# Optimization experiments

Measured on AMD Instinct MI355X. Metric: run time of the kernel, lower is better.

## Reference

```python
import math
import jax
import jax.numpy as jnp
from jax import lax
import numpy as np

D_MODEL = 1024
BATCH = 8
SEQ = 8192
DEPTH = 2

GRID_W = 64
HEAD_DIM = 64
N_BRANCH = 4
BRANCH_W = 512
A_HEADS = 4
A_QK_W = A_HEADS * 2 * HEAD_DIM
A_V_W = A_HEADS * 2 * HEAD_DIM
B_PATTERNS = ((128, 1), (512, 4), (2048, 16))
B_HEADS = 8
B_QBLOCK = 64
B_W = B_HEADS * HEAD_DIM
C_HEADS = 8
C_W = C_HEADS * HEAD_DIM
NA_KH = 8
NA_KW = 16
NA_COLBLOCK = 16
NA_COLSPAN = 32
D_HEADS = 8
D_KV_HEADS = 2
D_Q_W = D_HEADS * HEAD_DIM
D_KV_W = D_KV_HEADS * HEAD_DIM
ROPE_THETA = 10000.0
Q_BLOCK = 128
D_FF = 4 * D_MODEL
GATE_W = N_BRANCH * D_MODEL
IN_W = 2 * A_QK_W + A_V_W + 3 * B_W * 3 + 3 * C_W + D_Q_W + 2 * D_KV_W + GATE_W
EPS = 1e-6
NEG_INF = -1e30
F32 = jnp.float32


def rms_norm(x, g):
    xf = x.astype(F32)
    y = xf * lax.rsqrt(jnp.mean(xf * xf, axis=-1, keepdims=True) + EPS)
    return (y * g.astype(F32)).astype(x.dtype)


def alibi_slopes(n):
    return jnp.asarray(np.array([2.0 ** (-8.0 * (i + 1) / n) for i in range(n)], dtype=np.float32))


def split_cols(x, sizes):
    points, acc = [], 0
    for s in sizes[:-1]:
        acc += s
        points.append(acc)
    return jnp.split(x, points, axis=-1)


def diff_attention(q, k, v, lam, subln_g, out_scale):
    B_, S, H = q.shape[:3]
    nb = S // Q_BLOCK
    slopes = alibi_slopes(H)
    pos = jnp.arange(S)
    scale = HEAD_DIM ** -0.5
    qb = q.reshape(B_, nb, Q_BLOCK, H, 2, HEAD_DIM).transpose(1, 0, 2, 3, 4, 5)

    def block(args):
        i, qi = args
        tq = i * Q_BLOCK + jnp.arange(Q_BLOCK)
        dist = jnp.abs(tq[:, None] - pos[None, :]).astype(F32)
        bias = -slopes[:, None, None] * dist[None]
        s = jnp.einsum('bqhcd,bshcd->bhcqs', qi, k, preferred_element_type=F32) * scale
        p = jax.nn.softmax(s + bias[None, :, None], axis=-1)
        a = p[:, :, 0] - lam * p[:, :, 1]
        return jnp.einsum('bhqs,bshe->bqhe', a.astype(v.dtype), v)

    o = lax.map(block, (jnp.arange(nb), qb))
    o = o.transpose(1, 0, 2, 3, 4).reshape(B_, S, H, 2 * HEAD_DIM)
    o = rms_norm(o, subln_g) * out_scale
    return o.reshape(B_, S, H * 2 * HEAD_DIM)


def dilated_pattern(q, k, v, dil, radius, slopes):
    B_, S, H, Dh = q.shape
    L = S // dil
    nb = -(-L // B_QBLOCK)
    Lp = nb * B_QBLOCK
    pad = Lp - L

    def to_sub(x):
        return x.reshape(B_, L, dil, H, Dh).transpose(0, 2, 1, 3, 4)

    qs = jnp.pad(to_sub(q), ((0, 0), (0, 0), (0, pad), (0, 0), (0, 0)))
    ks = jnp.pad(to_sub(k), ((0, 0), (0, 0), (radius, pad + radius), (0, 0), (0, 0)))
    vs = jnp.pad(to_sub(v), ((0, 0), (0, 0), (radius, pad + radius), (0, 0), (0, 0)))
    span = B_QBLOCK + 2 * radius
    kidx = jnp.arange(nb)[:, None] * B_QBLOCK + jnp.arange(span)[None, :]
    kb = ks[:, :, kidx]
    vb = vs[:, :, kidx]
    qb = qs.reshape(B_, dil, nb, B_QBLOCK, H, Dh)
    qpos = jnp.arange(Lp).reshape(nb, B_QBLOCK)
    kpos = kidx - radius
    rel = kpos[:, None, :] - qpos[:, :, None]
    valid = (jnp.abs(rel) <= radius) & (kpos[:, None, :] >= 0) & (kpos[:, None, :] < L)
    dist = (jnp.abs(rel) * dil).astype(F32)
    bias = -slopes[None, :, None, None] * dist[:, None]
    s = jnp.einsum('bjnqhd,bjnkhd->bjnhqk', qb, kb, preferred_element_type=F32) * (Dh ** -0.5) + bias
    s = jnp.where(valid[:, None], s, NEG_INF)
    m = jnp.max(s, axis=-1)
    p = jnp.exp(s - m[..., None])
    den = jnp.sum(p, axis=-1)
    o = jnp.einsum('bjnhqk,bjnkhd->bjnqhd', p.astype(v.dtype), vb, preferred_element_type=F32)
    o = o / den.transpose(0, 1, 2, 4, 3)[..., None]
    o = o.reshape(B_, dil, Lp, H, Dh)[:, :, :L].transpose(0, 2, 1, 3, 4).reshape(B_, S, H, Dh)

    def back(t):
        t = t.transpose(0, 1, 2, 4, 3).reshape(B_, dil, Lp, H)[:, :, :L]
        return t.transpose(0, 2, 1, 3).reshape(B_, S, H)

    return o, back(m), back(den)


def dilated_mixture(b_qkv):
    B_, S = b_qkv.shape[:2]
    slopes = alibi_slopes(B_HEADS)
    outs, ms, dens = [], [], []
    for g, (window, dil) in enumerate(B_PATTERNS):
        o, m, den = dilated_pattern(b_qkv[:, :, g, 0], b_qkv[:, :, g, 1], b_qkv[:, :, g, 2],
                                    dil, window // (2 * dil), slopes)
        outs.append(o)
        ms.append(m)
        dens.append(den)
    m_star = jnp.max(jnp.stack(ms), axis=0)
    ws = [d * jnp.exp(m - m_star) for d, m in zip(dens, ms)]
    num = ws[0][..., None] * outs[0]
    tot = ws[0]
    for w, o in zip(ws[1:], outs[1:]):
        num = num + w[..., None] * o
        tot = tot + w
    out = num / tot[..., None]
    return out.astype(b_qkv.dtype).reshape(B_, S, B_W)


def neighbourhood_attention(q, k, v, rpb):
    B_, S, H, Dh = q.shape
    rows = S // GRID_W
    kh = min(NA_KH, rows)
    ncb = GRID_W // NA_COLBLOCK
    K = kh * NA_COLSPAN
    qg = q.reshape(B_, rows, GRID_W, H, Dh)
    kg = k.reshape(B_, rows, GRID_W, H, Dh)
    vg = v.reshape(B_, rows, GRID_W, H, Dh)
    qcol = jnp.arange(GRID_W).reshape(ncb, NA_COLBLOCK)
    qstart = jnp.clip(qcol - NA_KW // 2, 0, GRID_W - NA_KW)
    kstart = jnp.clip(jnp.arange(ncb) * NA_COLBLOCK - NA_KW // 2, 0, GRID_W - NA_COLSPAN)
    kcol = kstart[:, None] + jnp.arange(NA_COLSPAN)[None, :]
    col_ok = (kcol[:, None, :] >= qstart[:, :, None]) & (kcol[:, None, :] < qstart[:, :, None] + NA_KW)
    mask = jnp.broadcast_to(col_ok[:, :, None, :], (ncb, NA_COLBLOCK, kh, NA_COLSPAN)).reshape(ncb, NA_COLBLOCK, K)
    col_idx = jnp.clip(kcol[:, None, :] - qcol[:, :, None] + NA_KW - 1, 0, 2 * NA_KW - 2)

    def row_fn(r):
        rs = jnp.clip(r - kh // 2, 0, rows - kh)
        kr = lax.dynamic_slice_in_dim(kg, rs, kh, axis=1)[:, :, kcol]
        vr = lax.dynamic_slice_in_dim(vg, rs, kh, axis=1)[:, :, kcol]
        kr = kr.transpose(0, 2, 1, 3, 4, 5).reshape(B_, ncb, K, H, Dh)
        vr = vr.transpose(0, 2, 1, 3, 4, 5).reshape(B_, ncb, K, H, Dh)
        qr = lax.dynamic_index_in_dim(qg, r, axis=1, keepdims=False).reshape(B_, ncb, NA_COLBLOCK, H, Dh)
        row_idx = rs + jnp.arange(kh) - r + NA_KH - 1
        bias = rpb[:, row_idx[None, None, :, None], col_idx[:, :, None, :]]
        bias = bias.reshape(H, ncb, NA_COLBLOCK, K).astype(F32)
        s = jnp.einsum('bcqhd,bckhd->bhcqk', qr, kr, preferred_element_type=F32) * (Dh ** -0.5) + bias[None]
        s = jnp.where(mask[None, None], s, NEG_INF)
        p = jax.nn.softmax(s, axis=-1)
        o = jnp.einsum('bhcqk,bckhd->bcqhd', p.astype(vr.dtype), vr)
        return o.reshape(B_, GRID_W, H, Dh)

    o = lax.map(row_fn, jnp.arange(rows))
    return o.transpose(1, 0, 2, 3, 4).reshape(B_, S, H * Dh)


def _rotate(x, pos):
    n = x.shape[-1] // 2
    inv = ROPE_THETA ** (-jnp.arange(n, dtype=F32) / n)
    ang = pos.astype(F32)[:, None] * inv[None, :]
    cos = jnp.cos(ang)[None, :, None, :]
    sin = jnp.sin(ang)[None, :, None, :]
    x1, x2 = x[..., :n], x[..., n:]
    return jnp.concatenate([x1 * cos - x2 * sin, x2 * cos + x1 * sin], axis=-1)


def axial_rope(x, row_pos, col_pos):
    xf = x.astype(F32)
    half = x.shape[-1] // 2
    out = jnp.concatenate([_rotate(xf[..., :half], row_pos), _rotate(xf[..., half:], col_pos)], axis=-1)
    return out.astype(x.dtype)


def gqa_attention(q, k, v):
    B_, S, Hq, Dh = q.shape
    Hkv = k.shape[2]
    rep = Hq // Hkv
    nb = S // Q_BLOCK
    qb = q.reshape(B_, nb, Q_BLOCK, Hkv, rep, Dh).transpose(1, 0, 2, 3, 4, 5)

    def block(qi):
        s = jnp.einsum('bqgrd,bsgd->bgrqs', qi, k, preferred_element_type=F32) * (Dh ** -0.5)
        p = jax.nn.softmax(s, axis=-1)
        return jnp.einsum('bgrqs,bsgd->bqgrd', p.astype(v.dtype), v)

    o = lax.map(block, qb)
    return o.transpose(1, 0, 2, 3, 4, 5).reshape(B_, S, Hq * Dh)


def setup_inputs(seed: int = 0) -> dict:
    key = jax.random.key(seed)
    ks = jax.random.split(key, 14)

    def nrm(k, shape, scale):
        return scale * jax.random.normal(k, shape, F32)

    return {
        'x': nrm(ks[0], (BATCH, SEQ, D_MODEL), 1.0),
        'norm_mix': 1.0 + nrm(ks[1], (DEPTH, D_MODEL), 0.05),
        'w_in': nrm(ks[2], (DEPTH, D_MODEL, IN_W), D_MODEL ** -0.5),
        'b_gate': nrm(ks[3], (DEPTH, GATE_W), 0.1),
        'diff_lambda': nrm(ks[4], (DEPTH, 4, HEAD_DIM), 0.1),
        'diff_subln': 1.0 + nrm(ks[5], (DEPTH, 2 * HEAD_DIM), 0.05),
        'na_rpb': nrm(ks[6], (DEPTH, C_HEADS, 2 * NA_KH - 1, 2 * NA_KW - 1), 0.1),
        'qk_norm': 1.0 + nrm(ks[7], (DEPTH, 2, HEAD_DIM), 0.05),
        'w_branch': nrm(ks[8], (DEPTH, N_BRANCH, BRANCH_W, D_MODEL), BRANCH_W ** -0.5),
        'w_out': nrm(ks[9], (DEPTH, D_MODEL, D_MODEL), D_MODEL ** -0.5),
        'norm_ffn': 1.0 + nrm(ks[10], (DEPTH, D_MODEL), 0.05),
        'w_ff1': nrm(ks[11], (DEPTH, D_MODEL, D_FF), D_MODEL ** -0.5),
        'w_ff2': nrm(ks[12], (DEPTH, D_FF, D_MODEL), D_FF ** -0.5),
        'norm_final': 1.0 + nrm(ks[13], (D_MODEL,), 0.05),
    }


def reference(x, norm_mix, w_in, b_gate, diff_lambda, diff_subln, na_rpb, qk_norm, w_branch, w_out,
              norm_ffn, w_ff1, w_ff2, norm_final):
    B_, S, _ = x.shape
    pos = jnp.arange(S)
    row_pos = pos // GRID_W
    col_pos = pos % GRID_W
    sizes = [A_QK_W, A_QK_W, A_V_W, len(B_PATTERNS) * 3 * B_W, C_W, C_W, C_W, D_Q_W, D_KV_W, D_KV_W, GATE_W]
    for l in range(DEPTH):
        h = rms_norm(x, norm_mix[l])
        proj = jnp.einsum('bsd,de->bse', h, w_in[l])
        a_q, a_k, a_v, b_qkv, c_q, c_k, c_v, d_q, d_k, d_v, gate = split_cols(proj, sizes)

        lamp = diff_lambda[l].astype(F32)
        lam_init = 0.8 - 0.6 * math.exp(-0.3 * l)
        lam = jnp.exp(jnp.sum(lamp[0] * lamp[1])) - jnp.exp(jnp.sum(lamp[2] * lamp[3])) + lam_init
        y_a = diff_attention(a_q.reshape(B_, S, A_HEADS, 2, HEAD_DIM), a_k.reshape(B_, S, A_HEADS, 2, HEAD_DIM),
                             a_v.reshape(B_, S, A_HEADS, 2 * HEAD_DIM), lam, diff_subln[l], 1.0 - lam_init)

        y_b = dilated_mixture(b_qkv.reshape(B_, S, len(B_PATTERNS), 3, B_HEADS, HEAD_DIM))

        y_c = neighbourhood_attention(c_q.reshape(B_, S, C_HEADS, HEAD_DIM), c_k.reshape(B_, S, C_HEADS, HEAD_DIM),
                                      c_v.reshape(B_, S, C_HEADS, HEAD_DIM), na_rpb[l])

        qd = axial_rope(rms_norm(d_q.reshape(B_, S, D_HEADS, HEAD_DIM), qk_norm[l, 0]), row_pos, col_pos)
        kd = axial_rope(rms_norm(d_k.reshape(B_, S, D_KV_HEADS, HEAD_DIM), qk_norm[l, 1]), row_pos, col_pos)
        y_d = gqa_attention(qd, kd, d_v.reshape(B_, S, D_KV_HEADS, HEAD_DIM))

# ... rest of the reference not shown
```

## Files before the change

kernel.hip:

```cpp
#include <hip/hip_runtime.h>
#include <hip/hip_cooperative_groups.h>
#include <hip/hip_bf16.h>
#include <cstdio>
#include <cstdint>
#include <cmath>
namespace cg = cooperative_groups;

constexpr int BATCH = 8, SEQ = 8192, DM = 1024, NTOK = BATCH * SEQ, INW = 12544, DFF = 4096, DEPTH = 2;
constexpr int GB = 2, TG = GB * SEQ, NGRP = BATCH / GB;
constexpr float EPS = 1e-6f;
constexpr float LOG2E = 1.4426950408889634f;
constexpr float C2 = 0.125f * LOG2E;
constexpr int COL_AQ = 0, COL_AK = 512, COL_AV = 1024, COL_B = 1536, COL_CQ = 6144, COL_CK = 6656, COL_CV = 7168, COL_DQ = 7680, COL_DK = 8192, COL_DV = 8320, COL_GATE = 8448;
constexpr size_t MiB = 1u << 20;
constexpr size_t WS_WIN = 0, WS_WBR = 49 * MiB, WS_WOUT = 57 * MiB, WS_W1 = 61 * MiB, WS_W2 = 77 * MiB, WS_STAT = 93 * MiB, WS_H = 96 * MiB, WS_ATMP = 128 * MiB,
                 WS_BTMP = 160 * MiB, WS_Y = 208 * MiB, WS_MERGED = 272 * MiB, WS_Z = 304 * MiB, WS_PROJ = 432 * MiB, WS_NRM = 824 * MiB, WS_BAR = 824 * MiB + 512 * 1024, WS_SSQM = 825 * MiB, WS_SSQF = 826 * MiB, WS_XB = 827 * MiB, WS_END = 955 * MiB;
constexpr int LDS_BYTES = 151552, TAB_OFF = 131072, MISC_OFF = 147072, SSQ_OFF = 147456;

#define LAS __attribute__((address_space(3)))
typedef unsigned short bf16_t;
typedef short bf16x8 __attribute__((ext_vector_type(8)));
typedef float f32x4 __attribute__((ext_vector_type(4)));
typedef unsigned u32x4 __attribute__((ext_vector_type(4)));
typedef unsigned u32x2 __attribute__((ext_vector_type(2)));
// ... 575 lines not shown
    KRD(GL, 1); GAPB(o[3] = __builtin_amdgcn_mfma_f32_32x32x16_bf16(PAF(0), FFR(9), o[3], 0, 0, 0), C1, 2);   FRD(12); \
    KRD(GL, 2); GAPB(o[2] = __builtin_amdgcn_mfma_f32_32x32x16_bf16(PAF(1), FFR(10), o[2], 0, 0, 0), C1, 4);  FRD(13); \
    KRD(GL, 3); GAPB(o[3] = __builtin_amdgcn_mfma_f32_32x32x16_bf16(PAF(1), FFR(11), o[3], 0, 0, 0), C1, 6);  FRD(14); \
    GAPB(o[2] = __builtin_amdgcn_mfma_f32_32x32x16_bf16(PAF(2), FFR(12), o[2], 0, 0, 0), C1, 8);  FRD(15); \
    GAPB(o[3] = __builtin_amdgcn_mfma_f32_32x32x16_bf16(PAF(2), FFR(13), o[3], 0, 0, 0), C1, 10); \
    GAPB(o[2] = __builtin_amdgcn_mfma_f32_32x32x16_bf16(PAF(3), FFR(14), o[2], 0, 0, 0), C1, 12); \
    GAPB(o[3] = __builtin_amdgcn_mfma_f32_32x32x16_bf16(PAF(3), FFR(15), o[3], 0, 0, 0), C1, 14); \
    } while (0)
  int t = 1;
  for (; t + 5 < NT; t += 2) {
    STEP(pB0, pB1, pA0, pA1, t, true, true, true);     WAIT_BAR(3); RESC(); ROT();
    STEP(pA0, pA1, pB0, pB1, t + 1, true, true, true); WAIT_BAR(3); RESC(); ROT();
  }
  #define ENDW(tt) do { if ((tt) + 3 < NT) { WAIT_BAR(3); } else if ((tt) + 2 < NT) { WAIT_BAR(2); } else { WAIT_BAR(0); } } while (0)
  for (; t + 1 < NT; t += 2) {
    STEP(pB0, pB1, pA0, pA1, t, (t + 3 < NT), (t + 1 < NT), (t + 1 < NT));         ENDW(t);     RESC(); ROT();
    STEP(pA0, pA1, pB0, pB1, t + 1, (t + 4 < NT), (t + 2 < NT), (t + 2 < NT));     ENDW(t + 1); RESC(); ROT();
  }
  STEP(pB0, pB1, pA0, pA1, NT - 1, false, false, false); RESC();
  { float sacc = pB0[0] + pB0[1]; _Pragma("unroll") for (int r = 2; r < 16; ++r) sacc += pB0[r]; _Pragma("unroll") for (int r = 0; r < 16; ++r) sacc += pB1[r]; l_reg += sacc;
    pw0 = (u32x4){PKW(pB0, 0), PKW(pB0, 2), PKW(pB0, 4), PKW(pB0, 6)}; pw1 = (u32x4){PKW(pB0, 8), PKW(pB0, 10), PKW(pB0, 12), PKW(pB0, 14)}; pw2 = (u32x4){PKW(pB1, 0), PKW(pB1, 2), PKW(pB1, 4), PKW(pB1, 6)}; pw3 = (u32x4){PKW(pB1, 8), PKW(pB1, 10), PKW(pB1, 12), PKW(pB1, 14)};
    SBAR(); pv(o, vb0 + 2 * sl_cur, PAF(0), PAF(1), PAF(2), PAF(3)); pv(o + 2, vb0 + 2 * sl_cur + 8192, PAF(0), PAF(1), PAF(2), PAF(3)); }
  #undef PKW
  #undef PAF
  #undef VFR
  #undef WFR
  #undef PIN
  #undef MX3
  #undef GAPA
  #undef GAPB
  #undef EX
  #undef VRD
  #undef FOFF
  #undef FRD
  #undef FFR
  #undef KRD
  #undef STEP
  #undef ENDW
  { auto rr = __builtin_amdgcn_permlane32_swap(__float_as_uint(l_reg), __float_as_uint(l_reg), false, false); l_reg = __uint_as_float(rr[0]) + __uint_as_float(rr[1]); }
  if (hi == 0) wsf[32 + r32] = l_reg; asm volatile("s_waitcnt lgkmcnt(0)" ::: "memory");
  float rli[16];
  #pragma unroll
  for (int r = 0; r < 16; ++r) rli[r] = __builtin_amdgcn_rcpf(wsf[32 + crow(r, hi)]);
  bf16* Ow = A_.O + (wid * QBLK) * A_.os;
  { bf16* stg = (bf16*)(shm + L8_QO) + wid * 2048;
    #pragma unroll
    for (int hv = 0; hv < 2; ++hv) {
      #pragma unroll
      for (int r = 0; r < 16; ++r) { const int orow = crow(r, hi);
        #pragma unroll
        for (int d0 = 0; d0 < 2; ++d0) stg[orow * 64 + d0 * 32 + r32] = __float2bfloat16(o[2 * hv + d0][r] * rli[r]); }
      asm volatile("s_waitcnt lgkmcnt(0)" ::: "memory");
      #pragma unroll
      for (int i = 0; i < 4; ++i) { const int row = i * 8 + (lane >> 3), ch = lane & 7; const u32x4 v = *(const u32x4*)(stg + row * 64 + ch * 8); *(u32x4*)(Ow + row * A_.os + hv * 64 + ch * 8) = v; }
      asm volatile("s_waitcnt lgkmcnt(0)" ::: "memory"); } }
  asm volatile("s_waitcnt lgkmcnt(0)\n\ts_barrier" ::: "memory");
  #undef DMA_K
  #undef DMA_V
  #undef QLD
  #undef NB
  #undef CMASK
  #undef RESC
  #undef ROT
}
#undef SBAR
#undef WAIT_BAR
}

__device__ __forceinline__ void transpose_item(const float* W, int K, int N, bf16_t* WT, LAS float* scr, int item, int lane, const float* gk = nullptr) {
    const int nblk = N / 32, kb = item / nblk, nb = item % nblk, k0 = 64 * kb, n0 = 32 * nb;
#pragma unroll 8
    for (int i = 0; i < 32; ++i) { const int kk = 2 * i + (lane >> 5); const float gg = gk ? gk[k0 + kk] : 1.f; scr[kk * 33 + (lane & 31)] = W[(size_t)(k0 + kk) * N + n0 + (lane & 31)] * gg; }
    asm volatile("s_waitcnt lgkmcnt(0)" ::: "memory");
    const int c = lane & 7;
#pragma unroll
    for (int j = 0; j < 4; ++j) { const int n = (lane >> 3) + 8 * j; const LAS float* s = scr + (8 * c) * 33 + n;
        u32x4 o; o.x = pk2(s[0 * 33], s[1 * 33]); o.y = pk2(s[2 * 33], s[3 * 33]); o.z = pk2(s[4 * 33], s[5 * 33]); o.w = pk2(s[6 * 33], s[7 * 33]);
        *(u32x4*)(WT + (size_t)(n0 + n) * K + k0 + 8 * c) = o; }
    asm volatile("s_waitcnt lgkmcnt(0)" ::: "memory");
}
__device__ __forceinline__ void rms_row_bf16(const float* xrow, const float* g, bf16_t* orow, int lane) {
    const f32x4* xr = (const f32x4*)xrow + lane; const f32x4* gr = (const f32x4*)g + lane;
    f32x4 v[4]; float s = 0.f;
#pragma unroll
    for (int j = 0; j < 4; ++j) { v[j] = xr[64 * j]; s += (v[j].x * v[j].x + v[j].y * v[j].y) + (v[j].z * v[j].z + v[j].w * v[j].w); }
    const float rs = rsqrtf(wave_sum(s) * (1.f / DM) + EPS);
    u32x2* o8 = (u32x2*)orow + lane;
#pragma unroll
    for (int j = 0; j < 4; ++j) { const f32x4 gg = gr[64 * j]; u32x2 w; w.x = pk2(v[j].x * rs * gg.x, v[j].y * rs * gg.y); w.y = pk2(v[j].z * rs * gg.z, v[j].w * rs * gg.w); o8[64 * j] = w; }
}
__device__ __forceinline__ void sincos_red(float a, float& s, float& c) {
    const float q = rintf(a * 0.636619772367581f); const int iq = (int)q;
    float r = fmaf(q, -1.5703125f, a); r = fmaf(q, -4.837512969970703125e-4f, r); r = fmaf(q, -7.54978995489188216e-8f, r);
    const float r2 = r * r;
    const float sp = r + r * r2 * (-1.6666654611e-1f + r2 * (8.3321608736e-3f + r2 * (-1.9515295891e-4f)));
    const float cp = 1.0f - 0.5f * r2 + r2 * r2 * (4.166664568298827e-2f + r2 * (-1.388731625493765e-3f + r2 * 2.443315711809948e-5f));
    const int k = iq & 3;
    s = (k == 0) ? sp : (k == 1) ? cp : (k == 2) ? -sp : -cp;
    c = (k == 0) ? cp : (k == 1) ? -sp : (k == 2) ? -cp : sp;
}

#define XB_TMO      128
#define XB_XCNT(j)  (256  + 64 * (j))
#define XB_XSUB(j)  (1280 + 64 * (j))
#define XB_XGEN(j)  (2304 + 64 * (j))
#define XB_TOP      3328
#define XB_TOPGEN   3392
#define XCD_BAR_WORDS 3456
#define XB_SPIN_CAP (1u << 18)

__device__ __forceinline__ unsigned xb_ld(unsigned* p)              { return __hip_atomic_load(p, __ATOMIC_RELAXED, __HIP_MEMORY_SCOPE_AGENT); }
__device__ __forceinline__ unsigned xb_add(unsigned* p, unsigned v) { return __hip_atomic_fetch_add(p, v, __ATOMIC_RELAXED, __HIP_MEMORY_SCOPE_AGENT); }
__device__ __forceinline__ unsigned xb_xcc_id() { return (unsigned)__builtin_amdgcn_s_getreg((3 << 11) | 20) & 0xFu; }
#define XB_SPIN(cond, bar) do { unsigned _sp = 0; while (cond) { __builtin_amdgcn_s_sleep(1); \
    if ((++_sp & 255u) == 0u) { if (xb_ld(&(bar)[XB_TMO])) break; if (_sp > XB_SPIN_CAP) { atomicAdd(&(bar)[XB_TMO], 1u); break; } } } } while (0)

struct XcdBarrier {
    unsigned* bar; unsigned x;
    volatile LAS unsigned* st;
};

__device__ __forceinline__ XcdBarrier xcd_barrier_post(unsigned* bar, volatile LAS unsigned* st) {
    XcdBarrier b; b.bar = bar; b.x = xb_xcc_id(); b.st = st;
    if (threadIdx.x == 0) (void)xb_add(&bar[XB_XCNT(b.x)], 1u);
    return b;
}
__device__ __forceinline__ void xcd_barrier_complete(unsigned* bar, unsigned x, unsigned& nloc, unsigned& nx) {
    const unsigned G = gridDim.x * gridDim.y * gridDim.z;
    unsigned sum, cnt, mine, sp = 0u;
    for (;;) {
        sum = 0u; cnt = 0u; mine = 0u;
#pragma unroll
        for (unsigned j = 0; j < 16; ++j) { const unsigned c = xb_ld(&bar[XB_XCNT(j)]); sum += c; cnt += (c > 0u) ? 1u : 0u; mine = (j == x) ? c : mine; }
        if (sum == G) break;
        __builtin_amdgcn_s_sleep(1);
        if ((++sp & 255u) == 0u) { if (xb_ld(&bar[XB_TMO])) break; if (sp > XB_SPIN_CAP) { atomicAdd(&bar[XB_TMO], 1u); break; } }
    }
    nloc = mine > 0u ? mine : 1u; nx = cnt > 0u ? cnt : 1u;
}

__device__ __forceinline__ void xcd_barrier(const XcdBarrier& b) {
    asm volatile("s_waitcnt vmcnt(0)" ::: "memory");
    __syncthreads();
    if (threadIdx.x == 0) {
        unsigned* bar = b.bar;
        __builtin_amdgcn_s_waitcnt(0);
        unsigned nloc = b.st[0], nx = b.st[1];
        if (nloc == 0u) { xcd_barrier_complete(bar, b.x, nloc, nx); b.st[0] = nloc; b.st[1] = nx; }
        const unsigned old = xb_add(&bar[XB_XSUB(b.x)], 1u);
        const unsigned gen = old / nloc;
        if (old + 1u == (gen + 1u) * nloc) {
            __builtin_amdgcn_fence(__ATOMIC_RELEASE, "agent");
            asm volatile("s_waitcnt vmcnt(0)" ::: "memory");
            const unsigned og = xb_add(&bar[XB_TOP], 1u);
            const unsigned tg = og / nx;
            if (og + 1u == (tg + 1u) * nx) xb_add(&bar[XB_TOPGEN], 1u);
            else XB_SPIN(xb_ld(&bar[XB_TOPGEN]) == tg, bar);
            __builtin_amdgcn_fence(__ATOMIC_ACQUIRE, "agent");
            xb_add(&bar[XB_XGEN(b.x)], 1u);
            asm volatile("s_waitcnt vmcnt(0)" ::: "memory");
        } else {
            XB_SPIN(xb_ld(&bar[XB_XGEN(b.x)]) == gen, bar);
            __builtin_amdgcn_fence(__ATOMIC_ACQUIRE, "agent");
            asm volatile("s_waitcnt vmcnt(0)" ::: "memory");
        }
    }
    __syncthreads();
}


struct Args { const float* in[14]; float* out; unsigned char* ws; };

__global__ void __launch_bounds__(512) mk_fwd(Args args) {
    extern __shared__ __attribute__((aligned(16))) unsigned char lds[];
    cg::grid_group grid = cg::this_grid();
    const int tid0 = threadIdx.x, wave = __builtin_amdgcn_readfirstlane(tid0 >> 6);
#define FRESH_LANE() int tid = tid0; asm volatile("" : "+v"(tid)); const int lane = tid & 63
    const int G = gridDim.x, bx = blockIdx.x;
    const int vcu = (G % 8 == 0) ? (bx % 8) * (G / 8) + bx / 8 : bx;
    const int gw = vcu * 8 + wave, NGW = G * 8;
    LAS unsigned char* ldsl = (LAS unsigned char*)lds;
    if (tid0 < 8) ((LAS unsigned*)(ldsl + MISC_OFF))[tid0] = 0u;
    __syncthreads();
    const XcdBarrier xbar = xcd_barrier_post((unsigned*)(args.ws + WS_BAR), (volatile LAS unsigned*)(ldsl + MISC_OFF));
#define ws (args.ws)
#define x_in (args.in[0])
#define norm_mix (args.in[1])
#define w_in (args.in[2])
#define b_gate (args.in[3])
#define diff_lambda (args.in[4])
#define diff_subln (args.in[5])
#define na_rpb (args.in[6])
#define qk_norm (args.in[7])
#define w_branch (args.in[8])
#define w_out (args.in[9])
#define norm_ffn (args.in[10])
#define w_ff1 (args.in[11])
#define w_ff2 (args.in[12])
#define norm_final (args.in[13])
#define xout (args.out)
#define WinT ((bf16_t*)(ws + WS_WIN))
#define WbrT ((bf16_t*)(ws + WS_WBR))
#define WoutT ((bf16_t*)(ws + WS_WOUT))
#define W1T ((bf16_t*)(ws + WS_W1))
#define W2T ((bf16_t*)(ws + WS_W2))
#define STAT ((float*)(ws + WS_STAT))
#define H ((bf16_t*)(ws + WS_H))
#define ATMP ((bf16_t*)(ws + WS_ATMP))
#define BTMP ((bf16_t*)(ws + WS_BTMP))
#define Y ((bf16_t*)(ws + WS_Y))
#define MERGED ((bf16_t*)(ws + WS_MERGED))
#define Z ((bf16_t*)(ws + WS_Z))
#define U ((bf16_t*)(ws + WS_Z))
#define PROJ ((bf16_t*)(ws + WS_PROJ))
#define XB ((bf16_t*)(ws + WS_XB))
#define SSQM ((float*)(ws + WS_SSQM))
#define SSQF ((float*)(ws + WS_SSQF))
#define NRMQ ((unsigned*)(ws + WS_NRM))
#define NRMK ((unsigned*)(ws + WS_NRM) + 1024)

    {
        FRESH_LANE();
        LAS float* scr = (LAS float*)(ldsl + wave * 16384);
        constexpr int I_IN = (DM / 64) * (INW / 32), I_BR = (512 / 64) * (DM / 32), I_OUT = (DM / 64) * (DM / 32), I_1 = (DM / 64) * (DFF / 32), I_2 = (DFF / 64) * (DM / 32);
        constexpr int NITEMS = 2 * I_IN + 8 * I_BR + 2 * I_OUT + 2 * I_1 + 2 * I_2;
        for (int it = gw; it < NITEMS; it += NGW) {
            int r = it;
            if (r < 2 * I_IN) { const int l = r / I_IN; transpose_item(w_in + (size_t)l * DM * INW, DM, INW, WinT + (size_t)l * INW * DM, scr, r % I_IN, lane, norm_mix + l * DM); continue; } r -= 2 * I_IN;
            if (r < 8 * I_BR) { const int ln = r / I_BR; transpose_item(w_branch + (size_t)ln * 512 * DM, 512, DM, WbrT + (size_t)ln * DM * 512, scr, r % I_BR, lane); continue; } r -= 8 * I_BR;
            if (r < 2 * I_OUT) { const int l = r / I_OUT; transpose_item(w_out + (size_t)l * DM * DM, DM, DM, WoutT + (size_t)l * DM * DM, scr, r % I_OUT, lane); continue; } r -= 2 * I_OUT;
            if (r < 2 * I_1) { const int l = r / I_1; transpose_item(w_ff1 + (size_t)l * DM * DFF, DM, DFF, W1T + (size_t)l * DFF * DM, scr, r % I_1, lane, norm_ffn + l * DM); continue; } r -= 2 * I_1;
            { const int l = r / I_2; transpose_item(w_ff2 + (size_t)l * DFF * DM, DFF, DM, W2T + (size_t)l * DM * DFF, scr, r % I_2, lane); }
        }
        for (int m = gw; m < NTOK; m += NGW) {
            const f32x4* xr = (const f32x4*)(x_in + (size_t)m * DM) + lane; u32x2* o8 = (u32x2*)(XB + (size_t)m * DM) + lane; float sq = 0.f;
#pragma unroll
            for (int j = 0; j < 4; ++j) { const f32x4 v = xr[64 * j]; sq += (v.x * v.x + v.y * v.y) + (v.z * v.z + v.w * v.w); u32x2 w; w.x = pk2(v.x, v.y); w.y = pk2(v.z, v.w); o8[64 * j] = w; }
            sq = wave_sum(sq);
            if (lane == 0) *(f32x4*)(SSQM + (size_t)m * 4) = (f32x4){sq, 0.f, 0.f, 0.f};
        }
    }
    grid.sync();

    for (int l = 0; l < DEPTH; ++l) {
        { FRESH_LANE(); LAS float* tab = (LAS float*)(ldsl + TAB_OFF); for (int i = tid; i < 8 * 465; i += 512) tab[i] = na_rpb[l * 8 * 465 + i] * LOG2E; }
        __syncthreads();
        for (int grp = 0; grp < NGRP; ++grp) {
            const size_t tok0 = (size_t)grp * TG;
            const float* xsrc = (l == 0) ? x_in : xout;
            {
                pg8::Gemm g{XB + tok0 * DM, WinT + (size_t)l * INW * DM, DM, DM, DM, 1 << 30, 0}; pg8::StaticOrder S; S.init(TG, INW, G, bx);
                if (bx == 0) { FRESH_LANE(); NRMQ[tid] = 0u; NRMQ[tid + 512] = 0u; if (tid < 16) NRMQ[1024 + tid] = 0u; (void)lane; }
                pg8::Epi<0> E{PROJ, nullptr, nullptr, b_gate + l * 4096, INW, SSQM + tok0 * 4, nullptr, nullptr, nullptr};
                pg8::gemm_phase(ldsl, g, S, E);
            }
            xcd_barrier(xbar);
            {
                FRESH_LANE();
                const float inv = exp2f(-(float)(lane & 15) * 0.8304820237218406f);
                const float gq = qk_norm[l * 128 + lane], gk = qk_norm[l * 128 + 64 + lane];
                const int per = (TG + NGW - 1) / NGW;
                float mq = 0.f, mk = 0.f; int cu = -1;
                u32x4 qv, kv, qvn = {}, kvn = {}; unsigned short rw[10], rwn[10] = {};
#define P3_LOAD(QV, KV, RW, mm) do { const bf16_t* ar_ = PROJ + (size_t)(mm) * INW; QV = *(const u32x4*)(ar_ + COL_AQ + lane * 8); KV = *(const u32x4*)(ar_ + COL_AK + lane * 8); \
                    _Pragma("unroll") for (int hd = 0; hd < 10; ++hd) RW[hd] = ar_[COL_DQ + hd * 64 + lane]; } while (0)
                if (gw * per < TG) P3_LOAD(qv, kv, rw, gw * per);
                for (int i = 0; i < per; ++i) {
                    const int m = gw * per + i; if (m >= TG) break;
                    if (i + 1 < per && m + 1 < TG) P3_LOAD(qvn, kvn, rwn, m + 1);
                    if ((m >> 8) != cu) { if (cu >= 0 && (lane & 7) == 0) { atomicMax(NRMQ + cu * 8 + (lane >> 3), __float_as_uint(mq)); atomicMax(NRMK + (cu >> 5) * 8 + (lane >> 3), __float_as_uint(mk)); } cu = m >> 8; mq = 0.f; mk = 0.f; }
                    const int s = (int)((tok0 + m) % SEQ); const float pos = (float)((lane < 32) ? (s >> 6) : (s & 63));
                    float sn, cs; sincos_red(pos * inv, sn, cs);
                    { float nq = 0.f, nk = 0.f;
#pragma unroll
                      for (int e = 0; e < 4; ++e) { nq += bflo(qv[e]) * bflo(qv[e]) + bfhi(qv[e]) * bfhi(qv[e]); nk += bflo(kv[e]) * bflo(kv[e]) + bfhi(kv[e]) * bfhi(kv[e]); }
                      nq += __shfl_xor(nq, 1); nk += __shfl_xor(nk, 1); nq += __shfl_xor(nq, 2); nk += __shfl_xor(nk, 2); nq += __shfl_xor(nq, 4); nk += __shfl_xor(nk, 4);
                      mq = fmaxf(mq, sqrtf(nq)); mk = fmaxf(mk, sqrtf(nk)); }
                    bf16_t* row = PROJ + (size_t)m * INW + COL_DQ;
#pragma unroll
                    for (int hd = 0; hd < 10; ++hd) {
                        const float v = __uint_as_float((unsigned)rw[hd] << 16);
                        const float rn = rsqrtf(wave_sum(v * v) * (1.f / 64.f) + EPS);
                        const float y = v * rn * (hd < 8 ? gq : gk);
                        const float p = __shfl_xor(y, 16);
                        float o = ((lane >> 4) & 1) ? (y * cs + p * sn) : (y * cs - p * sn);
                        if (hd < 8) o *= C2;
                        row[hd * 64 + lane] = (bf16_t)f2bf(o);
                    }
                    qv = qvn; kv = kvn;
#pragma unroll
                    for (int hd = 0; hd < 10; ++hd) rw[hd] = rwn[hd];
                }
#undef P3_LOAD
                if (cu >= 0 && (lane & 7) == 0) { atomicMax(NRMQ + cu * 8 + (lane >> 3), __float_as_uint(mq)); atomicMax(NRMK + (cu >> 5) * 8 + (lane >> 3), __float_as_uint(mk)); }
            }
            xcd_barrier(xbar);
            {
                using namespace attn_body;
                char* shm = (char*)lds;
                {
                    unsigned* qctr = (unsigned*)(ws + WS_BAR) + 3584 + (l * NGRP + grp) * 8;
                    volatile LAS unsigned* slot = (volatile LAS unsigned*)(ldsl + MISC_OFF + 32);
                    const int myx = (G % 8 == 0) ? (vcu / (G / 8)) : 0;
                    for (int qq = 0; qq < 8; ++qq) {
                        const int sx = (myx + qq) & 7;
                        for (;;) {
                            if (tid0 == 0) *slot = atomicAdd(qctr + sx, 1u);
                            __syncthreads();
                            const int j = (int)*slot;
                            __syncthreads();
                            if (j >= 128) break;
                            const int qb = j & 31; AttnArgs a{}; a.qs = INW; a.ks = INW; a.NT = 128; a.tlo = 0; a.thi = 127;
                            if (j >= 32 && j < 96) { const int ds = 2 * sx + ((j - 32) >> 5), bb = ds >> 3, h = ds & 7; const size_t tb = (size_t)bb * SEQ;
                                a.Q = (const bf16*)(PROJ + (tb + qb * 256) * INW + COL_DQ + h * 64); a.K = (const bf16*)(PROJ + tb * INW + COL_DK + (h >> 2) * 64);
                                a.V = (const bf16*)(PROJ + tb * INW + COL_DV + (h >> 2) * 64); a.O = (bf16*)(Y + (tb + qb * 256) * 2048 + 1536 + h * 64); a.os = 2048;
                                attn_unit<MD, 8>(a, shm);
                            } else { const int bb = sx >> 2, hh = ((j < 32) ? 2 : 0) + ((sx >> 1) & 1), comp = sx & 1; const size_t tb = (size_t)bb * SEQ;
                                a.Q = (const bf16*)(PROJ + (tb + qb * 256) * INW + COL_AQ + hh * 128 + comp * 64); a.K = (const bf16*)(PROJ + tb * INW + COL_AK + hh * 128 + comp * 64);
                                a.V = (const bf16*)(PROJ + tb * INW + COL_AV + hh * 128); a.O = (bf16*)(ATMP + (tb + qb * 256) * 1024 + (hh * 2 + comp) * 128); a.os = 1024;
                                a.s2 = exp2f(-2.f * (float)(hh + 1)) * LOG2E;
                                const float Bs = __uint_as_float(NRMQ[(bb * 32 + qb) * 8 + hh * 2 + comp]) * __uint_as_float(NRMK[bb * 8 + hh * 2 + comp]) * 1.02f + 0.25f;
                                const float dlim = fminf((150.f + 2.f * Bs) / a.s2, 1.0e6f), q0f = (float)(qb * 256);
                                int tlo = max(0, (int)floorf((q0f - 63.f - dlim) * (1.f / 64.f))), thi = min(127, (int)ceilf((q0f + 255.f + dlim) * (1.f / 64.f)));
                                if (((thi - tlo + 1) & 1) != 0) { if (tlo > 0) --tlo; else ++thi; }
                                tlo = __builtin_amdgcn_readfirstlane(tlo); thi = __builtin_amdgcn_readfirstlane(thi);
                                a.K += (size_t)tlo * 64 * INW; a.V += (size_t)tlo * 64 * INW; a.q0 = qb * 256 - 64 * tlo; a.NT = thi - tlo + 1;
                                attn_unit128<8>(a, shm);
                            }
                        }
                    }
                }
                for (int u = vcu; u < GB * 24 * 32; u += G) {
                    const int sg = u >> 5, blk = u & 31, bb = sg / 24, k = sg % 24, gp = k >> 3, h = k & 7, dsh = 2 * gp, dil = 1 << dsh;
                    const int nblk = 32 >> dsh, res = blk / nblk, i0 = (blk % nblk) * 256, L = SEQ >> dsh;
                    const long tq = (long)bb * SEQ + res + (long)i0 * dil, tk = (long)bb * SEQ + res + (long)(i0 - 64) * dil;
                    AttnArgs a{}; a.qs = dil * INW; a.ks = dil * INW; a.os = dil * 1536; a.NT = 6; a.tlo = (i0 == 0) ? 1 : 0; a.thi = (i0 + 256 == L) ? 4 : 5;
                    const int cq = COL_B + gp * 1536 + h * 64;
                    a.Q = (const bf16*)(PROJ + tq * INW + cq); a.K = (const bf16*)(PROJ + tk * INW + cq + 512); a.V = (const bf16*)(PROJ + tk * INW + cq + 1024);
                    a.O = (bf16*)(BTMP + tq * 1536 + gp * 512 + h * 64);
                    a.s2 = exp2f(-(float)(h + 1)) * (float)dil * LOG2E; a.stat = STAT + (tq * 24 + gp * 8 + h) * 2; a.ss = dil * 48;
                    attn_unit<MB, 8>(a, shm);
                }
                for (int u = vcu; u < GB * 8 * 32; u += G) {
                    const int sg = u >> 5, qb = u & 31, bb = sg >> 3, h = sg & 7, r0 = 4 * qb, kb = min(max(r0 - 4, 0), 116); const size_t tb = (size_t)bb * SEQ;
                    AttnArgs a{}; a.qs = INW; a.ks = INW; a.os = 2048; a.NT = 12; a.tlo = 0; a.thi = 11; a.q0 = r0; a.kb = kb;
                    a.Q = (const bf16*)(PROJ + (tb + r0 * 64) * INW + COL_CQ + h * 64); a.K = (const bf16*)(PROJ + (tb + kb * 64) * INW + COL_CK + h * 64);
                    a.V = (const bf16*)(PROJ + (tb + kb * 64) * INW + COL_CV + h * 64); a.O = (bf16*)(Y + (tb + r0 * 64) * 2048 + 1024 + h * 64);
                    a.tab = (lds_fptr)((lds_cptr)shm + TAB_OFF) + h * 465;
                    attn_unit<MC, 8>(a, shm);
                }
            }
            xcd_barrier(xbar);
            {
                FRESH_LANE();
                int l_ = l; asm volatile("" : "+s"(l_));
                const float lam_init = (l_ == 0) ? 0.2f : (0.8f - 0.6f * 0.7408182206817179f);
                float lam;
                { const float* lp = diff_lambda + l * 256; const float a = lp[lane] * lp[64 + lane], b = lp[128 + lane] * lp[192 + lane]; lam = expf(wave_sum(a)) - expf(wave_sum(b)) + lam_init; lam = __uint_as_float(__builtin_amdgcn_readfirstlane(__float_as_uint(lam))); }
                const float out_scale = 1.f - lam_init;
                const float g0 = diff_subln[l * 128 + 2 * lane], g1 = diff_subln[l * 128 + 2 * lane + 1];
                const int h = lane >> 3, d8 = (lane & 7) * 8;
                unsigned aw[8]; u32x4 bw[3]; float sv[6];
#define P5_LOAD(AW, BW, SV, mm) do { const unsigned* at_ = (const unsigned*)(ATMP + (size_t)(mm) * 1024); _Pragma("unroll") for (int q = 0; q < 8; ++q) AW[q] = at_[q * 64 + lane]; \
                    const bf16_t* bt_ = BTMP + (size_t)(mm) * 1536 + h * 64 + d8; _Pragma("unroll") for (int g = 0; g < 3; ++g) BW[g] = *(const u32x4*)(bt_ + g * 512); \
                    const float* st_ = STAT + (size_t)(mm) * 48 + h * 2; _Pragma("unroll") for (int g = 0; g < 3; ++g) { SV[2 * g] = st_[16 * g]; SV[2 * g + 1] = st_[16 * g + 1]; } } while (0)
                for (int m = gw; m < TG; m += NGW) {
                    P5_LOAD(aw, bw, sv, m);
                    unsigned* yr = (unsigned*)(Y + (size_t)m * 2048);
#pragma unroll
                    for (int hh = 0; hh < 4; ++hh) {
                        const unsigned w0 = aw[hh * 2], w1 = aw[hh * 2 + 1];
                        const float d0 = bflo(w0) - lam * bflo(w1), d1 = bfhi(w0) - lam * bfhi(w1);
                        const float rn = rsqrtf(wave_sum(d0 * d0 + d1 * d1) * (1.f / 128.f) + EPS) * out_scale;
                        yr[hh * 64 + lane] = pk2(d0 * rn * g0, d1 * rn * g1);
                    }
                    const float m0 = sv[0], l0 = sv[1], m1 = sv[2], l1 = sv[3], m2 = sv[4], l2 = sv[5];
                    const float ms = fmaxf(m0, fmaxf(m1, m2));
                    const float w0 = l0 * exp2f(m0 - ms), w1 = l1 * exp2f(m1 - ms), w2 = l2 * exp2f(m2 - ms); const float inv = 1.f / (w0 + w1 + w2);
                    const u32x4 a0 = bw[0], a1 = bw[1], a2 = bw[2];
                    u32x4 o;
#pragma unroll
                    for (int e = 0; e < 4; ++e) { const float lo = (w0 * bflo(a0[e]) + w1 * bflo(a1[e]) + w2 * bflo(a2[e])) * inv, hi = (w0 * bfhi(a0[e]) + w1 * bfhi(a1[e]) + w2 * bfhi(a2[e])) * inv; o[e] = pk2(lo, hi); }
                    *(u32x4*)(Y + (size_t)m * 2048 + 512 + h * 64 + d8) = o;
                }
#undef P5_LOAD
            }
            xcd_barrier(xbar);
            {
                pg8::Gemm g{Y, WbrT + (size_t)l * 4096 * 512, 2048, 512, 512, 4, 512}; pg8::StaticOrder S; S.init(TG, 4096, G, bx);
                pg8::Epi<1> E{Z, nullptr, nullptr, nullptr, 4096, nullptr, nullptr, nullptr, nullptr};
                pg8::gemm_phase(ldsl, g, S, E);
            }
            xcd_barrier(xbar);
            { FRESH_LANE();
            u32x4 gv[2][4], zv[2][4];
#define P7_LOAD(GV, ZV, mm) do { const bf16_t* gr_ = PROJ + (size_t)(mm) * INW + COL_GATE + lane * 8; const bf16_t* zr_ = Z + (size_t)(mm) * 4096 + lane * 8; \
                _Pragma("unroll") for (int jj = 0; jj < 2; ++jj) _Pragma("unroll") for (int n = 0; n < 4; ++n) { GV[jj][n] = *(const u32x4*)(gr_ + n * 1024 + jj * 512); ZV[jj][n] = *(const u32x4*)(zr_ + n * 1024 + jj * 512); } } while (0)
            for (int m = gw; m < TG; m += NGW) {
                P7_LOAD(gv, zv, m);
#pragma unroll
                for (int j = 0; j < 2; ++j) { const int c = lane * 8 + j * 512; float acc[8] = {0.f, 0.f, 0.f, 0.f, 0.f, 0.f, 0.f, 0.f};
#pragma unroll
                    for (int n = 0; n < 4; ++n) {
#pragma unroll
                        for (int e = 0; e < 4; ++e) { acc[2 * e] += bflo(gv[j][n][e]) * bflo(zv[j][n][e]); acc[2 * e + 1] += bfhi(gv[j][n][e]) * bfhi(zv[j][n][e]); } }
                    u32x4 o; o.x = pk2(acc[0], acc[1]); o.y = pk2(acc[2], acc[3]); o.z = pk2(acc[4], acc[5]); o.w = pk2(acc[6], acc[7]);
                    *(u32x4*)(MERGED + (size_t)m * DM + c) = o; }
#undef P7_LOAD
            } }
            xcd_barrier(xbar);
            {
                pg8::Gemm g{MERGED, WoutT + (size_t)l * DM * DM, DM, DM, DM, 1 << 30, 0}; pg8::StaticOrder S; S.init(TG, DM, G, bx);
                pg8::Epi<3> E{nullptr, xout + tok0 * DM, xsrc + tok0 * DM, nullptr, DM, nullptr, H, SSQF, (LAS float*)(ldsl + SSQ_OFF)};
                pg8::gemm_phase(ldsl, g, S, E);
            }
            xcd_barrier(xbar);
            {
                pg8::Gemm g{H, W1T + (size_t)l * DFF * DM, DM, DM, DM, 1 << 30, 0}; pg8::StaticOrder S; S.init(TG, DFF, G, bx);
                pg8::Epi<2> E{U, nullptr, nullptr, nullptr, DFF, SSQF, nullptr, nullptr, nullptr};
                pg8::gemm_phase(ldsl, g, S, E);
            }
            xcd_barrier(xbar);
            {
                pg8::Gemm g{U, W2T + (size_t)l * DM * DFF, DFF, DFF, DFF, 1 << 30, 0}; pg8::StaticOrder S; S.init(TG, DM, G, bx);
                pg8::Epi<3> E{nullptr, xout + tok0 * DM, xout + tok0 * DM, nullptr, DM, nullptr, XB + tok0 * DM, SSQM + tok0 * 4, (LAS float*)(ldsl + SSQ_OFF)};
                pg8::gemm_phase(ldsl, g, S, E);
            }
            if (l == DEPTH - 1 && grp == NGRP - 1) xcd_barrier(xbar);
        }
    }
    FRESH_LANE();
    for (int m = gw; m < NTOK; m += NGW) {
        f32x4* o = (f32x4*)(xout + (size_t)m * DM) + lane; const f32x4* g4 = (const f32x4*)norm_final + lane;
        f32x4 v[4]; float s = 0.f;
#pragma unroll
        for (int j = 0; j < 4; ++j) { v[j] = o[64 * j]; s += (v[j].x * v[j].x + v[j].y * v[j].y) + (v[j].z * v[j].z + v[j].w * v[j].w); }
        const float r = rsqrtf(wave_sum(s) * (1.f / DM) + EPS);
#pragma unroll
        for (int j = 0; j < 4; ++j) { const f32x4 g = g4[64 * j]; o[64 * j] = (f32x4){v[j].x * r * g.x, v[j].y * r * g.y, v[j].z * r * g.z, v[j].w * r * g.w}; }
    }
}

#undef ws
#undef x_in
#undef norm_mix
#undef w_in
#undef b_gate
#undef diff_lambda
#undef diff_subln
#undef na_rpb
#undef qk_norm
#undef w_branch
#undef w_out
#undef norm_ffn
#undef w_ff1
#undef w_ff2
#undef norm_final
#undef xout
#undef WinT
#undef WbrT
#undef WoutT
#undef W1T
#undef W2T
#undef STAT
#undef H
#undef ATMP
#undef BTMP
#undef Y
#undef MERGED
#undef Z
#undef U
#undef PROJ
#undef NRMQ
#undef XB
#undef SSQM
#undef SSQF
#undef NRMK

extern "C" void kernel_launch(void* const* d_in, const int* in_sizes, int n_in, void* d_out, int out_size, void* d_ws, size_t ws_size, hipStream_t stream) {
    static int grid_blocks = 0;
    if (!grid_blocks) {
        int dev = 0, cus = 0, per_cu = 0;
        (void)hipGetDevice(&dev);
        (void)hipDeviceGetAttribute(&cus, hipDeviceAttributeMultiprocessorCount, dev);
        (void)hipFuncSetAttribute((const void*)mk_fwd, hipFuncAttributeMaxDynamicSharedMemorySize, LDS_BYTES);
        (void)hipOccupancyMaxActiveBlocksPerMultiprocessor(&per_cu, (const void*)mk_fwd, 512, LDS_BYTES);
        if (per_cu < 1) per_cu = 1;
        grid_blocks = cus * per_cu;
        if (ws_size < WS_END || n_in != 14) { fprintf(stderr, "kernel_launch: workspace %zu < %zu or n_in %d != 14\n", ws_size, (size_t)WS_END, n_in); grid_blocks = -1; }
    }
    if (grid_blocks < 0) return;
    (void)hipMemsetAsync((char*)d_ws + WS_BAR, 0, 16384, stream);
    Args a{};
    for (int i = 0; i < 14; ++i) a.in[i] = (const float*)d_in[i];
    a.out = (float*)d_out; a.ws = (unsigned char*)d_ws;
    void* kargs[] = {&a};
    hipError_t e = hipLaunchCooperativeKernel((const void*)mk_fwd, dim3(grid_blocks), dim3(512), kargs, LDS_BYTES, stream);
    if (e != hipSuccess) fprintf(stderr, "cooperative launch failed: %s (grid %d)\n", hipGetErrorString(e), grid_blocks);
}
```

Baseline: 14.67 ms.

## Merge all attention mixers into one dynamic work-stealing queue per XCD

The mixer-B dilated and mixer-C neighbourhood attention loops, which were statically strided, now run as items in the atomic work queue that already held the mixer-A and mixer-D units. Each per-slot queue is extended to 288 items. The mixer-A index decoding is remapped, and mixer-B work is handed out two blocks per item. The aim is to balance the uneven long-attention units against the short ones so CUs do not sit idle before the XCD barrier. The risk is extra atomic traffic and a remapped indexing that must still cover every unit exactly once.

```diff
diff --git a/kernel.hip b/kernel.hip
--- a/kernel.hip
+++ b/kernel.hip
@@ -901,20 +901,26 @@
                     unsigned* qctr = (unsigned*)(ws + WS_BAR) + 3584 + (l * NGRP + grp) * 8;
                     volatile LAS unsigned* slot = (volatile LAS unsigned*)(ldsl + MISC_OFF + 32);
                     const int myx = (G % 8 == 0) ? (vcu / (G / 8)) : 0;
-                    for (int qq = 0; qq < 8; ++qq) {
-                        const int sx = (myx + qq) & 7;
-                        for (;;) {
-                            if (tid0 == 0) *slot = atomicAdd(qctr + sx, 1u);
-                            __syncthreads();
-                            const int j = (int)*slot;
-                            __syncthreads();
-                            if (j >= 128) break;
-                            const int qb = j & 31; AttnArgs a{}; a.qs = INW; a.ks = INW; a.NT = 128; a.tlo = 0; a.thi = 127;
-                            if (j >= 32 && j < 96) { const int ds = 2 * sx + ((j - 32) >> 5), bb = ds >> 3, h = ds & 7; const size_t tb = (size_t)bb * SEQ;
+                    int qq = 0;
+                    for (;;) {
+                        if (tid0 == 0) { int fj = -1, fx = 0;
+                            for (; qq < 8; ++qq) { const int x_ = (myx + qq) & 7; const int j_ = (int)atomicAdd(qctr + x_, 1u); if (j_ < 288) { fj = j_; fx = x_; break; } }
+                            slot[0] = (unsigned)fj; slot[1] = (unsigned)fx; }
+                        __syncthreads();
+                        const int j = (int)slot[0], sx = (int)slot[1];
+                        __syncthreads();
+                        if (j < 0) break;
+                        if (j < 128) {
+                            AttnArgs a{}; a.qs = INW; a.ks = INW; a.NT = 128; a.tlo = 0; a.thi = 127;
+                            if (j >= 32 && j < 96) { const int qb = j & 31, ds = 2 * sx + ((j - 32) >> 5), bb = ds >> 3, h = ds & 7; const size_t tb = (size_t)bb * SEQ;
                                 a.Q = (const bf16*)(PROJ + (tb + qb * 256) * INW + COL_DQ + h * 64); a.K = (const bf16*)(PROJ + tb * INW + COL_DK + (h >> 2) * 64);
                                 a.V = (const bf16*)(PROJ + tb * INW + COL_DV + (h >> 2) * 64); a.O = (bf16*)(Y + (tb + qb * 256) * 2048 + 1536 + h * 64); a.os = 2048;
                                 attn_unit<MD, 8>(a, shm);
-                            } else { const int bb = sx >> 2, hh = ((j < 32) ? 2 : 0) + ((sx >> 1) & 1), comp = sx & 1; const size_t tb = (size_t)bb * SEQ;
+                            } else {
+                                int bb, hh, comp, qb;
+                                if (j < 32) { bb = sx >> 2; hh = 2 + ((sx >> 1) & 1); comp = sx & 1; qb = j; }
+                                else { const int s1 = sx >> 1; bb = s1 >> 1; comp = s1 & 1; hh = (j < 112) ? 1 : 0; qb = (sx & 1) * 16 + ((j - 96) & 15); }
+                                const size_t tb = (size_t)bb * SEQ;
                                 a.Q = (const bf16*)(PROJ + (tb + qb * 256) * INW + COL_AQ + hh * 128 + comp * 64); a.K = (const bf16*)(PROJ + tb * INW + COL_AK + hh * 128 + comp * 64);
                                 a.V = (const bf16*)(PROJ + tb * INW + COL_AV + hh * 128); a.O = (bf16*)(ATMP + (tb + qb * 256) * 1024 + (hh * 2 + comp) * 128); a.os = 1024;
                                 a.s2 = exp2f(-2.f * (float)(hh + 1)) * LOG2E;
@@ -926,27 +932,28 @@
                                 a.K += (size_t)tlo * 64 * INW; a.V += (size_t)tlo * 64 * INW; a.q0 = qb * 256 - 64 * tlo; a.NT = thi - tlo + 1;
                                 attn_unit128<8>(a, shm);
                             }
+                        } else if (j < 192) {
+                            const int cs = 2 * sx + ((j - 128) >> 5), qb = (j - 128) & 31, bb = cs >> 3, h = cs & 7, r0 = 4 * qb, kb = min(max(r0 - 4, 0), 116); const size_t tb = (size_t)bb * SEQ;
+                            AttnArgs a{}; a.qs = INW; a.ks = INW; a.os = 2048; a.NT = 12; a.tlo = 0; a.thi = 11; a.q0 = r0; a.kb = kb;
+                            a.Q = (const bf16*)(PROJ + (tb + r0 * 64) * INW + COL_CQ + h * 64); a.K = (const bf16*)(PROJ + (tb + kb * 64) * INW + COL_CK + h * 64);
+                            a.V = (const bf16*)(PROJ + (tb + kb * 64) * INW + COL_CV + h * 64); a.O = (bf16*)(Y + (tb + r0 * 64) * 2048 + 1024 + h * 64);
+                            a.tab = (lds_fptr)((lds_cptr)shm + TAB_OFF) + h * 465;
+                            attn_unit<MC, 8>(a, shm);
+                        } else {
+                            const int p = j - 192, sg = 6 * sx + (p >> 4);
+                            for (int e = 0; e < 2; ++e) {
+                                const int blk = 2 * (p & 15) + e, bb = sg / 24, k = sg % 24, gp = k >> 3, h = k & 7, dsh = 2 * gp, dil = 1 << dsh;
+                                const int nblk = 32 >> dsh, res = blk / nblk, i0 = (blk % nblk) * 256, L = SEQ >> dsh;
+                                const long tq = (long)bb * SEQ + res + (long)i0 * dil, tk = (long)bb * SEQ + res + (long)(i0 - 64) * dil;
+                                AttnArgs a{}; a.qs = dil * INW; a.ks = dil * INW; a.os = dil * 1536; a.NT = 6; a.tlo = (i0 == 0) ? 1 : 0; a.thi = (i0 + 256 == L) ? 4 : 5;
+                                const int cq = COL_B + gp * 1536 + h * 64;
+                                a.Q = (const bf16*)(PROJ + tq * INW + cq); a.K = (const bf16*)(PROJ + tk * INW + cq + 512); a.V = (const bf16*)(PROJ + tk * INW + cq + 1024);
+                                a.O = (bf16*)(BTMP + tq * 1536 + gp * 512 + h * 64);
+                                a.s2 = exp2f(-(float)(h + 1)) * (float)dil * LOG2E; a.stat = STAT + (tq * 24 + gp * 8 + h) * 2; a.ss = dil * 48;
+                                attn_unit<MB, 8>(a, shm);
+                            }
                         }
                     }
-                }
-                for (int u = vcu; u < GB * 24 * 32; u += G) {
-                    const int sg = u >> 5, blk = u & 31, bb = sg / 24, k = sg % 24, gp = k >> 3, h = k & 7, dsh = 2 * gp, dil = 1 << dsh;
-                    const int nblk = 32 >> dsh, res = blk / nblk, i0 = (blk % nblk) * 256, L = SEQ >> dsh;
-                    const long tq = (long)bb * SEQ + res + (long)i0 * dil, tk = (long)bb * SEQ + res + (long)(i0 - 64) * dil;
-                    AttnArgs a{}; a.qs = dil * INW; a.ks = dil * INW; a.os = dil * 1536; a.NT = 6; a.tlo = (i0 == 0) ? 1 : 0; a.thi = (i0 + 256 == L) ? 4 : 5;
-                    const int cq = COL_B + gp * 1536 + h * 64;
-                    a.Q = (const bf16*)(PROJ + tq * INW + cq); a.K = (const bf16*)(PROJ + tk * INW + cq + 512); a.V = (const bf16*)(PROJ + tk * INW + cq + 1024);
-                    a.O = (bf16*)(BTMP + tq * 1536 + gp * 512 + h * 64);
-                    a.s2 = exp2f(-(float)(h + 1)) * (float)dil * LOG2E; a.stat = STAT + (tq * 24 + gp * 8 + h) * 2; a.ss = dil * 48;
-                    attn_unit<MB, 8>(a, shm);
-                }
-                for (int u = vcu; u < GB * 8 * 32; u += G) {
-                    const int sg = u >> 5, qb = u & 31, bb = sg >> 3, h = sg & 7, r0 = 4 * qb, kb = min(max(r0 - 4, 0), 116); const size_t tb = (size_t)bb * SEQ;
-                    AttnArgs a{}; a.qs = INW; a.ks = INW; a.os = 2048; a.NT = 12; a.tlo = 0; a.thi = 11; a.q0 = r0; a.kb = kb;
-                    a.Q = (const bf16*)(PROJ + (tb + r0 * 64) * INW + COL_CQ + h * 64); a.K = (const bf16*)(PROJ + (tb + kb * 64) * INW + COL_CK + h * 64);
-                    a.V = (const bf16*)(PROJ + (tb + kb * 64) * INW + COL_CV + h * 64); a.O = (bf16*)(Y + (tb + r0 * 64) * 2048 + 1024 + h * 64);
-                    a.tab = (lds_fptr)((lds_cptr)shm + TAB_OFF) + h * 465;
-                    attn_unit<MC, 8>(a, shm);
                 }
             }
             xcd_barrier(xbar);
```

Measured after the change: 14.50 ms. Within noise of the previous version (-1.2%).
